# Kernel optimization log

Hardware: AMD Instinct MI355X
Metric: run time of the kernel (lower is better)

The kernel has to match this reference:

```python
import math
import jax, jax.numpy as jnp
from jax import lax

D_MODEL = 1024
BATCH = 16
SEQ = 4096
DEPTH = 4

GRID_W = 64
CTX_LEN = 256
HEAD_DIM = 64
ATTN_WIDTH = D_MODEL // 2
N_HEADS = ATTN_WIDTH // HEAD_DIM
KV_HEADS = N_HEADS // 4
Q_PER_KV = N_HEADS // KV_HEADS
KV_WIDTH = KV_HEADS * HEAD_DIM
WINDOW = 128
ATTN_BLOCK = WINDOW
ATTN_SCALE = HEAD_DIM ** -0.5
ROPE_BASE = 10000.0
ROPE_PAIRS = HEAD_DIM // 4
SSM_WIDTH = D_MODEL // 4
SSM_GROUP = 16
SSM_GROUPS = SSM_WIDTH // SSM_GROUP
SSM_STATE = 64
LOG_DT_MIN = math.log(1e-3)
LOG_DT_MAX = math.log(1e-1)
CONV_WIDTH = D_MODEL // 4
CONV_K = 3
MIX_WIDTH = ATTN_WIDTH + SSM_WIDTH + CONV_WIDTH
Q_END = ATTN_WIDTH
K_END = Q_END + KV_WIDTH
V_END = K_END + KV_WIDTH
U_END = V_END + SSM_WIDTH
GB_END = U_END + CONV_WIDTH
GC_END = GB_END + CONV_WIDTH
IN_COLS = GC_END + CONV_WIDTH
SPLITS = (Q_END, K_END, V_END, U_END, GB_END, GC_END)
D_FF = ((8 * D_MODEL // 3 + 127) // 128) * 128
MACARON = 0.5
N_MOD = 9
EPS = 1e-6
NEG_INF = -1e30


def _rms_norm(x, g):
    xf = x.astype(jnp.float32)
    xf = xf * lax.rsqrt(jnp.mean(xf * xf, axis=-1, keepdims=True) + EPS)
    return (xf * g.astype(jnp.float32)).astype(x.dtype)


def _modulate(x, g, shift, scale):
    return _rms_norm(x, g) * (1 + scale) + shift


def _gated_post(y, g, gate):
    return gate * _rms_norm(y, g)


def _swiglu(h, wg, wu, wd):
    return (jax.nn.silu(h @ wg) * (h @ wu)) @ wd


def _ffn_sublayer(x, m, s, g_pre, g_post, wg, wu, wd):
    h = _modulate(x, g_pre, m[:, 3 * s], m[:, 3 * s + 1])
    return _gated_post(_swiglu(h, wg, wu, wd), g_post, m[:, 3 * s + 2])


def _axial_rope_tables(length):
    rows = length // GRID_W
    row = jnp.repeat(jnp.arange(rows, dtype=jnp.float32), GRID_W)
    col = jnp.tile(jnp.arange(GRID_W, dtype=jnp.float32), rows)
    inv_freq = ROPE_BASE ** (-jnp.arange(ROPE_PAIRS, dtype=jnp.float32) / ROPE_PAIRS)
    ang = jnp.stack([row[:, None] * inv_freq, col[:, None] * inv_freq], axis=1)
    return jnp.cos(ang), jnp.sin(ang)


def _apply_rope(t, cos, sin):
    tf = t.astype(jnp.float32).reshape(t.shape[:-1] + (2, 2, ROPE_PAIRS))
    t1, t2 = tf[..., 0, :], tf[..., 1, :]
    cs, sn = cos[None, :, None], sin[None, :, None]
    out = jnp.stack([t1 * cs - t2 * sn, t2 * cs + t1 * sn], axis=-2)
    return out.reshape(t.shape).astype(t.dtype)


def _band(t, nb):
    b_, length = t.shape[:2]
    tp = jnp.pad(t, ((0, 0), (ATTN_BLOCK, ATTN_BLOCK), (0, 0), (0, 0)))
    return jnp.concatenate(
        [tp[:, o * ATTN_BLOCK:o * ATTN_BLOCK + length].reshape((b_, nb, ATTN_BLOCK) + t.shape[2:]) for o in range(3)],
        axis=2)


def _window_attention(q, k, v, kc, vc, sink):
    b_, length = q.shape[:2]
    nb = length // ATTN_BLOCK
    n_loc, n_ctx = 3 * ATTN_BLOCK, kc.shape[1]
    qb = (q * ATTN_SCALE).reshape(b_, nb, ATTN_BLOCK, KV_HEADS, Q_PER_KV, HEAD_DIM)
    kb, vb = _band(k, nb), _band(v, nb)
    s_loc = jnp.einsum('bnqkgd,bnjkd->bnkgqj', qb, kb).astype(jnp.float32)
    s_ctx = jnp.einsum('bnqkgd,bckd->bnkgqc', qb, kc).astype(jnp.float32)
    qi = jnp.arange(ATTN_BLOCK)[:, None]
    kj = jnp.arange(n_loc)[None, :]
    kpos = jnp.arange(nb)[:, None, None] * ATTN_BLOCK + kj[None] - ATTN_BLOCK
    valid = (jnp.abs(kj - ATTN_BLOCK - qi) <= WINDOW)[None] & (kpos >= 0) & (kpos < length)
    s_loc = jnp.where(valid[None, :, None, None], s_loc, NEG_INF)
    sink_l = jnp.broadcast_to(sink.astype(jnp.float32).reshape(1, 1, KV_HEADS, Q_PER_KV, 1, 1), s_loc.shape[:-1] + (1,))
    p = jax.nn.softmax(jnp.concatenate([s_loc, s_ctx, sink_l], axis=-1), axis=-1).astype(v.dtype)
    out = (jnp.einsum('bnkgqj,bnjkd->bnqkgd', p[..., :n_loc], vb)
           + jnp.einsum('bnkgqc,bckd->bnqkgd', p[..., n_loc:n_loc + n_ctx], vc))
    return out.reshape(b_, length, ATTN_WIDTH)


def _context_attention(qc, kc, vc, sink):
    b_, n_ctx = qc.shape[:2]
    qg = (qc * ATTN_SCALE).reshape(b_, n_ctx, KV_HEADS, Q_PER_KV, HEAD_DIM)
    s = jnp.einsum('bqkgd,bckd->bkgqc', qg, kc).astype(jnp.float32)
    sink_c = jnp.broadcast_to(sink.astype(jnp.float32).reshape(1, KV_HEADS, Q_PER_KV, 1, 1), s.shape[:-1] + (1,))
    p = jax.nn.softmax(jnp.concatenate([s, sink_c], axis=-1), axis=-1)[..., :n_ctx].astype(vc.dtype)
    return jnp.einsum('bkgqc,bckd->bqkgd', p, vc).reshape(b_, n_ctx, ATTN_WIDTH)


def _complex_combine(left, right):
    a1r, a1i, b1r, b1i = left
    a2r, a2i, b2r, b2i = right
    return (a2r * a1r - a2i * a1i,
            a2r * a1i + a2i * a1r,
            a2r * b1r - a2i * b1i + b2r,
            a2r * b1i + a2i * b1r + b2i)


def _zoh(lam_re, lam_im, log_step, b_re, b_im):
    lr, li = lam_re.astype(jnp.float32), lam_im.astype(jnp.float32)
    dt = jnp.exp(log_step.astype(jnp.float32))[:, None]
    mag = jnp.exp(lr * dt)
    ar, ai = mag * jnp.cos(li * dt), mag * jnp.sin(li * dt)
    den = lr * lr + li * li
    gr = ((ar - 1) * lr + ai * li) / den
    gi = (ai * lr - (ar - 1) * li) / den
    br, bi = b_re.astype(jnp.float32), b_im.astype(jnp.float32)
    bbr = gr[..., None] * br - gi[..., None] * bi
    bbi = gr[..., None] * bi + gi[..., None] * br
    return ar, ai, bbr, bbi


def _diag_scan(u, ar, ai, bbr, bbi, init, reverse):
    length = u.shape[1]
    bu_r = jnp.einsum('gph,blgh->blgp', bbr, u)
    bu_i = jnp.einsum('gph,blgh->blgp', bbi, u)
    if init is not None:
        ir, ii = init
        pos = length - 1 if reverse else 0
        bu_r = bu_r.at[:, pos].add(ar * ir - ai * ii)
        bu_i = bu_i.at[:, pos].add(ar * ii + ai * ir)
    a_r = jnp.broadcast_to(ar, (1, length) + ar.shape)
    a_i = jnp.broadcast_to(ai, (1, length) + ai.shape)
    _, _, s_r, s_i = lax.associative_scan(_complex_combine, (a_r, a_i, bu_r, bu_i), reverse=reverse, axis=1)
    return s_r, s_i


def _readout(cr, ci, sr, si):
    return jnp.einsum('ghp,blgp->blgh', cr, sr) - jnp.einsum('ghp,blgp->blgh', ci, si)


def _glu(y, w, b):
    g = jax.nn.gelu(y)
    return g * jax.nn.sigmoid(g @ w + b)


def _s5_mixer(u, uc, lam_re, lam_im, log_step, b_re, b_im, c_re, c_im, d_skip, w_glu, b_glu, ctx_out):
    b_, length, _ = u.shape
    n_ctx = uc.shape[1]
    uf = u.astype(jnp.float32).reshape(b_, length, SSM_GROUPS, SSM_GROUP)
    ucf = uc.astype(jnp.float32).reshape(b_, n_ctx, SSM_GROUPS, SSM_GROUP)
    d = d_skip.astype(jnp.float32).reshape(SSM_GROUPS, SSM_GROUP)
    y = d * uf
    yc = d * ucf if ctx_out else None
    for dirn in range(2):
        rev = dirn == 1
        ar, ai, bbr, bbi = _zoh(lam_re[dirn], lam_im[dirn], log_step[dirn], b_re[dirn], b_im[dirn])
        cr, ci = c_re[dirn].astype(jnp.float32), c_im[dirn].astype(jnp.float32)
        sc_r, sc_i = _diag_scan(ucf, ar, ai, bbr, bbi, None, rev)
        end = 0 if rev else -1
        s_r, s_i = _diag_scan(uf, ar, ai, bbr, bbi, (sc_r[:, end], sc_i[:, end]), rev)
        y = y + _readout(cr, ci, s_r, s_i)
        if ctx_out:
            yc = yc + _readout(cr, ci, sc_r, sc_i)
    out = _glu(y.reshape(b_, length, SSM_WIDTH).astype(u.dtype), w_glu, b_glu)
    out_c = _glu(yc.reshape(b_, n_ctx, SSM_WIDTH).astype(uc.dtype), w_glu, b_glu) if ctx_out else None
    return out, out_c


def _short_conv(t, w):
    tp = jnp.pad(t, ((0, 0), (1, 1), (0, 0)))
    return tp[:, :-2] * w[0] + tp[:, 1:-1] * w[1] + tp[:, 2:] * w[2]


def _token_mixer(h, hc, cos, sin, w_in, w_out, sink, lam_re, lam_im, log_step, b_re, b_im, c_re, c_im,
                 d_skip, w_glu, b_glu, conv_w, ctx_out):
    b_, length, _ = h.shape
    n_ctx = hc.shape[1]
    q, k, v, u, gb, gc, z = jnp.split(h @ w_in, SPLITS, axis=-1)
    q = _apply_rope(q.reshape(b_, length, N_HEADS, HEAD_DIM), cos, sin)
    k = _apply_rope(k.reshape(b_, length, KV_HEADS, HEAD_DIM), cos, sin)
    v = v.reshape(b_, length, KV_HEADS, HEAD_DIM)
    kc, vc, uc = jnp.split(hc @ w_in[:, Q_END:U_END], (KV_WIDTH, 2 * KV_WIDTH), axis=-1)
    kc = kc.reshape(b_, n_ctx, KV_HEADS, HEAD_DIM)
    vc = vc.reshape(b_, n_ctx, KV_HEADS, HEAD_DIM)
    attn = _window_attention(q, k, v, kc, vc, sink)
    ssm, ssm_c = _s5_mixer(u, uc, lam_re, lam_im, log_step, b_re, b_im, c_re, c_im, d_skip, w_glu, b_glu, ctx_out)
    conv = gb * _short_conv(gc * z, conv_w)
    y = jnp.concatenate([attn, ssm, conv], axis=-1) @ w_out
    if not ctx_out:
        return y, None
    qc = (hc @ w_in[:, :Q_END]).reshape(b_, n_ctx, N_HEADS, HEAD_DIM)
    gbc, gcc, zc = jnp.split(hc @ w_in[:, U_END:], (CONV_WIDTH, 2 * CONV_WIDTH), axis=-1)
    yc = jnp.concatenate([_context_attention(qc, kc, vc, sink), ssm_c, gbc * _short_conv(gcc * zc, conv_w)], axis=-1) @ w_out
    return y, yc


def setup_inputs(seed: int = 0) -> dict:
    key = jax.random.key(seed)
    ks = jax.random.split(key, 26)
    f32 = jnp.float32

    def nrm(k, shape, s):
        return jax.random.normal(k, shape, f32) * s

    sg = (DEPTH, 2, SSM_GROUPS, SSM_STATE)
    n_idx = jnp.arange(SSM_STATE, dtype=f32)
    return {
        'x': nrm(ks[0], (BATCH, SEQ, D_MODEL), 1.0),
        'c': nrm(ks[1], (BATCH, D_MODEL), 1.0),
        'ctx': nrm(ks[2], (BATCH, CTX_LEN, D_MODEL), 1.0),
        'c_ctx': nrm(ks[3], (D_MODEL,), 1.0),
        'w_ada': nrm(ks[4], (DEPTH, D_MODEL, N_MOD * D_MODEL), 0.5 * D_MODEL ** -0.5),
        'b_ada': nrm(ks[5], (DEPTH, N_MOD * D_MODEL), 0.02),
        'norm_pre': 1.0 + nrm(ks[6], (DEPTH, 3, D_MODEL), 0.02),
        'norm_post': 1.0 + nrm(ks[7], (DEPTH, 3, D_MODEL), 0.02),
        'ffn_w_gate': nrm(ks[8], (DEPTH, 2, D_MODEL, D_FF), D_MODEL ** -0.5),
        'ffn_w_up': nrm(ks[9], (DEPTH, 2, D_MODEL, D_FF), D_MODEL ** -0.5),
# ... rest of the reference not shown
```

## Files before the change

### kernel.hip

```cpp
#include <hip/hip_runtime.h>
#include <hip/hip_cooperative_groups.h>
#include <cstdio>
#include <cstdint>
namespace cg = cooperative_groups;

#define LAS __attribute__((address_space(3)))
typedef unsigned short bf16_t;
typedef short bf16x8 __attribute__((ext_vector_type(8)));
typedef short s16x4 __attribute__((ext_vector_type(4)));
typedef float f32x4 __attribute__((ext_vector_type(4)));
typedef float f32x16 __attribute__((ext_vector_type(16)));
typedef float f32x2 __attribute__((ext_vector_type(2)));
typedef __bf16 bf16x2_t __attribute__((ext_vector_type(2)));
typedef unsigned u32x4 __attribute__((ext_vector_type(4)));
typedef unsigned u32x2 __attribute__((ext_vector_type(2)));

constexpr int NB = 16, SEQL = 4096, NCTX = 256, DM = 1024, DEPTH = 4;
constexpr int ML = NB * SEQL;
constexpr int MC = NB * NCTX;
constexpr int MT = ML + MC;
constexpr int DFF = 2816, INC = 1792, NMOD = 9 * DM;
constexpr int NCHUNK = MT / 16;
constexpr int VTP = SEQL + NCTX;
constexpr float EPS = 1e-6f;
// ... 31 lines not shown
static_assert((size_t)MT * DFF * 2 <= 374 * MiB, "G fits");

__device__ __forceinline__ unsigned pk2(float lo, float hi) { f32x2 v = {lo, hi}; bf16x2_t b = __builtin_convertvector(v, bf16x2_t); return __builtin_bit_cast(unsigned, b); }
__device__ __forceinline__ unsigned short f2bf(float f) { unsigned u = __builtin_bit_cast(unsigned, f); return (unsigned short)((u + 0x7fffu + ((u >> 16) & 1u)) >> 16); }
__device__ __forceinline__ float bf2f(unsigned short b) { return __builtin_bit_cast(float, (unsigned)b << 16); }
__device__ __forceinline__ float silu_f(float g) { return g * __builtin_amdgcn_rcpf(1.0f + __builtin_amdgcn_exp2f(-g * LOG2E)); }
__device__ __forceinline__ float sigmoid_f(float g) { return __builtin_amdgcn_rcpf(1.0f + __builtin_amdgcn_exp2f(-g * LOG2E)); }
__device__ __forceinline__ float gelu_tanh_f(float y) { const float t = 0.7978845608028654f * (y + 0.044715f * y * y * y); return y * __builtin_amdgcn_rcpf(1.0f + __builtin_amdgcn_exp2f(-2.0f * LOG2E * t)); }
__device__ __forceinline__ float shx(float v, int lane, int o) { return __builtin_bit_cast(float, __builtin_amdgcn_ds_bpermute((lane ^ o) << 2, __builtin_bit_cast(int, v))); }
__device__ __forceinline__ float wave_sum(float v, int lane) {
#pragma unroll
    for (int o = 1; o < 64; o <<= 1) v += shx(v, lane, o);
    return v;
}
__device__ __forceinline__ float exp_f(float x) { return __builtin_amdgcn_exp2f(x * LOG2E); }

namespace pg8 {
constexpr int BM = 256, BK = 64, HALF = 128, HTB = HALF * BK * 2, STAGE_BYTES = 8 * HTB, NXCD = 8, WGM = 4;
__host__ __device__ __forceinline__ int lds_byte(int r, int c) { const int st = (r >> 4) * 2 + (c >> 5), rr = r & 15, cc = c & 31, ob = rr * 64 + cc * 2; return st * 1024 + (ob ^ (((ob >> 9) & 1) << 5)); }
__host__ __device__ __forceinline__ void stage_rc(int b, int& R, int& C) { const int st = b / 1024, sb = b % 1024, swz = sb ^ (((sb >> 9) & 1) << 5); R = (st >> 1) * 16 + swz / 64; C = (st & 1) * 32 + (swz % 64) / 2; }
__host__ __device__ __forceinline__ int perm32(int rho) { const int n = rho >> 4, i = rho & 15; return 8 * (i >> 2) + 4 * n + (i & 3); }

struct Unit { int pm, pn, z; };
struct Gemm { const bf16_t* A; const bf16_t* Bt; int M, N, K, lda, ldb; size_t zsA, zsB; int nz; };

struct StaticOrder {
    int nM, nN, nwg, G, c, nz;
    __device__ void init(int M, int N, int nz_, int G_, int c_) { nM = M / BM; nN = N / BM; nwg = nM * nN; G = G_; c = c_; nz = nz_; }
    __device__ bool next(int i, Unit& u) const {
        const long L = (long)i * G + c; if (L >= (long)nwg * nz) return false;
// ... 81 lines not shown
            PG8_BAR; PG8_WAIT_L(0); PG8_MMA(1, 0, At, B0); PG8_BAR; PG8_SCHED;
            PG8_STAGE(PG8_SB(0, 1), b2 + hstepB, voffB);
            PG8_WAIT_V(6); PG8_BAR; PG8_MMA(1, 1, At, B1); PG8_BAR;
            PG8_LDB(B0, 1, 0); PG8_SCHED; PG8_LDA(At, 1, 0); PG8_STAGE(PG8_SA(0, 1), a2 + hstepA, voffA);
            PG8_WAIT_L(8); PG8_BAR; PG8_WAIT_L(0); PG8_MMA(0, 0, At, B0); PG8_BAR; PG8_SCHED;
            PG8_LDB(B1, 1, 1); PG8_STAGE(PG8_SB(1, 0), b3, voffB);
            PG8_BAR; PG8_WAIT_L(0); PG8_MMA(0, 1, At, B1); PG8_BAR;
            PG8_LDA(At, 1, 1); PG8_STAGE(PG8_SA(1, 0), a3, voffA);
            PG8_BAR; PG8_WAIT_L(0); PG8_MMA(1, 0, At, B0); PG8_BAR; PG8_SCHED;
            PG8_STAGE(PG8_SB(1, 1), b3 + hstepB, voffB);
            PG8_WAIT_V(6); PG8_BAR; PG8_MMA(1, 1, At, B1); PG8_BAR;
            }
        }
        if constexpr (ALIGN_EPI) { if (wr == 0) PG8_BAR; }
        { const int lane_e = (int)__builtin_amdgcn_mbcnt_hi(~0u, __builtin_amdgcn_mbcnt_lo(~0u, 0u)); E(acc, cur, wr, wc, lane_e); }
        if (!has_next) break;
#pragma unroll
        for (int a = 0; a < 2; ++a)
#pragma unroll
            for (int b = 0; b < 2; ++b)
#pragma unroll
                for (int m = 0; m < 4; ++m)
#pragma unroll
                    for (int n = 0; n < 2; ++n) acc[a][b][m][n] = (f32x4){0.f, 0.f, 0.f, 0.f};
        cur = nxt; cA = nA; cB = nB; ++ui;
        if constexpr (ALIGN_EPI) { if (wr == 1) PG8_BAR; }
    }
    PG8_WAIT_V(0);
    if constexpr (!ALIGN_EPI) { if (wr == 0) PG8_BAR; }
    PG8_BAR;
#undef PG8_SA
#undef PG8_SB
#undef PG8_STAGE
#undef PG8_LDA
#undef PG8_LDB
#undef PG8_MMA
#undef PG8_WAIT_V
#undef PG8_WAIT_L
#undef PG8_BAR
#undef PG8_SCHED
}

typedef f32x4 Acc[2][2][4][2];

struct EpiSwiGLU {
    static constexpr bool PERM = true;
    bf16_t* G;
    __device__ __forceinline__ void operator()(const Acc& acc, const Unit& u, int wr, int wc, int lane) const {
        asm volatile("" : "+v"(lane)); const int fr = lane & 15, fq = lane >> 4;
        const int row0 = u.pm * BM + wr * 64 + fr, col0 = u.pn * 128 + wc * 32 + 8 * fq;
#pragma unroll
        for (int ai = 0; ai < 2; ++ai)
#pragma unroll
            for (int m = 0; m < 4; ++m) {
                const f32x4 g0 = acc[ai][0][m][0], g1 = acc[ai][0][m][1], u0 = acc[ai][1][m][0], u1 = acc[ai][1][m][1];
                u32x4 w;
                w.x = pk2(silu_f(g0[0]) * u0[0], silu_f(g0[1]) * u0[1]); w.y = pk2(silu_f(g0[2]) * u0[2], silu_f(g0[3]) * u0[3]);
                w.z = pk2(silu_f(g1[0]) * u1[0], silu_f(g1[1]) * u1[1]); w.w = pk2(silu_f(g1[2]) * u1[2], silu_f(g1[3]) * u1[3]);
                *(u32x4*)(G + (size_t)(row0 + ai * HALF + m * 16) * DFF + col0) = w;
            }
    }
};

struct EpiF32 {
    static constexpr bool PERM = false;
    float* Y; int ldc; size_t zs;
    __device__ __forceinline__ void operator()(const Acc& acc, const Unit& u, int wr, int wc, int lane) const {
        asm volatile("" : "+v"(lane)); const int fr = lane & 15, fq = lane >> 4;
        float* base = Y + (size_t)u.z * zs;
        const int row0 = u.pm * BM + wr * 64 + fr, col0 = u.pn * BM + wc * 32 + 4 * fq;
#pragma unroll
        for (int ai = 0; ai < 2; ++ai)
#pragma unroll
            for (int m = 0; m < 4; ++m) { float* rp = base + (size_t)(row0 + ai * HALF + m * 16) * ldc + col0;
#pragma unroll
                for (int bj = 0; bj < 2; ++bj)
#pragma unroll
                    for (int n = 0; n < 2; ++n) *(f32x4*)(rp + bj * HALF + n * 16) = acc[ai][bj][m][n]; }
    }
};

struct EpiBf16Y {
    static constexpr bool PERM = true;
    bf16_t* Y; bf16_t* Yz1;
    __device__ __forceinline__ void operator()(const Acc& acc, const Unit& u, int wr, int wc, int lane) const {
        asm volatile("" : "+v"(lane)); const int fr = lane & 15, fq = lane >> 4;
        const int row0 = u.pm * BM + wr * 64 + fr, col0 = u.pn * BM + wc * 32 + 8 * fq;
        bf16_t* Yb = u.z ? Yz1 : Y;
#pragma unroll
        for (int ai = 0; ai < 2; ++ai)
#pragma unroll
            for (int m = 0; m < 4; ++m) { bf16_t* rp = Yb + (size_t)(row0 + ai * HALF + m * 16) * DM + col0;
#pragma unroll
                for (int bj = 0; bj < 2; ++bj) { const f32x4 a0 = acc[ai][bj][m][0], a1 = acc[ai][bj][m][1];
                    *(u32x4*)(rp + bj * HALF) = (u32x4){pk2(a0[0], a0[1]), pk2(a0[2], a0[3]), pk2(a1[0], a1[1]), pk2(a1[2], a1[3])}; } }
    }
};

struct EpiWin {
    static constexpr bool PERM = false;
    bf16_t *Q, *Kb, *VT, *SSMA, *CZ; const f32x2* CS;
    __device__ __forceinline__ void operator()(const Acc& acc, const Unit& u, int wr, int wc, int lane) const {
        asm volatile("" : "+v"(lane)); const int fr = lane & 15, fq = lane >> 4;
        const int pn = u.pn; const bool isctx = u.pm >= (ML / BM);
        f32x4 cc = {1.f, 1.f, 1.f, 1.f}, ss = {0.f, 0.f, 0.f, 0.f};
#pragma unroll
        for (int ai = 0; ai < 2; ++ai)
#pragma unroll
            for (int m = 0; m < 4; ++m) {
                const int r = u.pm * BM + ai * HALF + wr * 64 + m * 16 + fr;
                int b, pos;
                if (!isctx) { b = r >> 12; pos = r & 4095; } else { const int rc = r - ML; b = rc >> 8; pos = rc & 255; }
                if (pn <= 2 && !isctx) {
                    const int v = (wc & 1) ? (pos & 63) : (pos >> 6);
                    const f32x2* t = CS + v * 16 + 4 * fq;
// ... 26 lines not shown
                    } else if (pn == 3) {
                        const int g0 = 8 * bj + 2 * wc;
                        bf16_t* p = SSMA + ((size_t)g0 * NCHUNK + (r >> 4)) * 512 + (r & 15) * 16 + 4 * fq;
                        *(u32x2*)p = (u32x2){pk2(a0[0], a0[1]), pk2(a0[2], a0[3])};
                        *(u32x2*)(p + (size_t)NCHUNK * 512) = (u32x2){pk2(a1[0], a1[1]), pk2(a1[2], a1[3])};
                    } else {
                        bf16_t* p = CZ + (size_t)r * 768 + (pn - 4) * 256 + cl;
                        *(u32x2*)p = (u32x2){pk2(a0[0], a0[1]), pk2(a0[2], a0[3])}; *(u32x2*)(p + 16) = (u32x2){pk2(a1[0], a1[1]), pk2(a1[2], a1[3])};
                    }
                }
            }
    }
};

struct EpiSsmOut {
    static constexpr bool PERM = false;
    bf16_t* YG;
    __device__ __forceinline__ void operator()(const Acc& acc, const Unit& u, int wr, int wc, int lane) const {
        asm volatile("" : "+v"(lane)); const int fr = lane & 15, fq = lane >> 4;
#pragma unroll
        for (int ai = 0; ai < 2; ++ai)
#pragma unroll
            for (int m = 0; m < 4; ++m) {
                const int r = u.pm * BM + ai * HALF + wr * 64 + m * 16 + fr;
#pragma unroll
                for (int bj = 0; bj < 2; ++bj)
#pragma unroll
                    for (int n = 0; n < 2; ++n) {
                        const int t = 8 * bj + 2 * wc + n; const f32x4 a = acc[ai][bj][m][n];
                        bf16_t* p = YG + (size_t)(r * 16 + t) * 256 + u.z * 16 + 4 * fq;
                        *(u32x2*)p = (u32x2){pk2(gelu_tanh_f(a[0]), gelu_tanh_f(a[1])), pk2(gelu_tanh_f(a[2]), gelu_tanh_f(a[3]))};
                    }
            }
    }
};

struct EpiGlu {
    static constexpr bool PERM = true;
    const bf16_t* YG; const float* bias; bf16_t* MIX;
    __device__ __forceinline__ void operator()(const Acc& acc, const Unit& u, int wr, int wc, int lane) const {
        asm volatile("" : "+v"(lane)); const int fr = lane & 15, fq = lane >> 4;
        const int row0 = u.pm * BM + wr * 64 + fr;
#pragma unroll
        for (int bj = 0; bj < 2; ++bj) {
            const int col0 = bj * HALF + wc * 32 + 8 * fq;
            const f32x4 b0 = *(const f32x4*)(bias + col0), b1 = *(const f32x4*)(bias + col0 + 4);
#pragma unroll
            for (int ai = 0; ai < 2; ++ai)
#pragma unroll
                for (int m = 0; m < 4; ++m) {
                    const size_t r = (size_t)(row0 + ai * HALF + m * 16);
                    const u32x4 gv = *(const u32x4*)(YG + r * 256 + col0);
                    const f32x4 a0 = acc[ai][bj][m][0] + b0, a1 = acc[ai][bj][m][1] + b1;
                    float gg[8];
                    gg[0] = bf2f((unsigned short)(gv.x & 0xffff)); gg[1] = bf2f((unsigned short)(gv.x >> 16)); gg[2] = bf2f((unsigned short)(gv.y & 0xffff)); gg[3] = bf2f((unsigned short)(gv.y >> 16));
                    gg[4] = bf2f((unsigned short)(gv.z & 0xffff)); gg[5] = bf2f((unsigned short)(gv.z >> 16)); gg[6] = bf2f((unsigned short)(gv.w & 0xffff)); gg[7] = bf2f((unsigned short)(gv.w >> 16));
                    u32x4 w;
                    w.x = pk2(gg[0] * sigmoid_f(a0[0]), gg[1] * sigmoid_f(a0[1])); w.y = pk2(gg[2] * sigmoid_f(a0[2]), gg[3] * sigmoid_f(a0[3]));
                    w.z = pk2(gg[4] * sigmoid_f(a1[0]), gg[5] * sigmoid_f(a1[1])); w.w = pk2(gg[6] * sigmoid_f(a1[2]), gg[7] * sigmoid_f(a1[3]));
                    *(u32x4*)(MIX + r * 1024 + 512 + col0) = w;
                }
        }
    }
};
}

constexpr int NWAVES = 8, NTHR = 512;
constexpr int NPHASES = 3 + 13 * DEPTH;
constexpr int LDS_BYTES = 147456;
struct Args { const float* in[25]; float* out; unsigned char* ws; int ph_lo, ph_hi; };

typedef __attribute__((address_space(4))) const Args CArgs;
struct InView { CArgs* ap; __device__ __forceinline__ const float* operator[](int i) const { return ap->in[i]; } };
struct Ctx {
    LAS unsigned char* lds;
    int tid, lane, wave, G, bid;
    InView in;
    float* out; unsigned char* ws;
};

__device__ __forceinline__ float* xrow_ptr(const Ctx& F, int r) { return r < ML ? F.out + (size_t)r * DM : (float*)(F.ws + WS_XC) + (size_t)(r - ML) * DM; }

__device__ __forceinline__ void transpose_item(const float* W, int Nsrc, int k0, int n0, bf16_t* WT, int Kd, int drow0, LAS float* scr, int lane) {
#pragma unroll 8
    for (int i = 0; i < 32; ++i) { const int kk = 2 * i + (lane >> 5); scr[kk * 33 + (lane & 31)] = W[(size_t)(k0 + kk) * Nsrc + n0 + (lane & 31)]; }
    asm volatile("s_waitcnt lgkmcnt(0)" ::: "memory");
    const int c = lane & 7;
// ... 46 lines not shown
            r -= I_GU * 16;
            if (r < I_D * 8) { const int ls = r / I_D; r %= I_D; const int kb = r / 32, nb = r % 32;
                transpose_item(F.in[10] + (size_t)ls * DFF * DM, DM, kb * 64, nb * 32, WD + (size_t)ls * DM * DFF, DFF, nb * 32, scr, F.lane); continue; }
            r -= I_D * 8;
            if (r < I_IN * 4) { const int l = r / I_IN; r %= I_IN; const int kb = r / 56, nb = r % 56;
                transpose_item(F.in[11] + (size_t)l * DM * INC, INC, kb * 64, nb * 32, WIN + (size_t)l * INC * DM, DM, nb * 32, scr, F.lane); continue; }
            r -= I_IN * 4;
            if (r < I_OUT * 4) { const int l = r / I_OUT; r %= I_OUT; const int kb = r / 32, nb = r % 32;
                transpose_item(F.in[12] + (size_t)l * DM * DM, DM, kb * 64, nb * 32, WOUT + (size_t)l * DM * DM, DM, nb * 32, scr, F.lane); continue; }
            r -= I_OUT * 4;
            { const int l = r / I_GLU; r %= I_GLU; const int kb = r / 8, nb = r % 8;
                transpose_item(F.in[22] + (size_t)l * 256 * 256, 256, kb * 64, nb * 32, WGLU + (size_t)l * 256 * 256, 256, nb * 32, scr, F.lane); }
        }
    }
    const int gt = F.bid * NTHR + F.tid;
    if (gt < 1024) {
        const int v = gt >> 4, i = gt & 15;
        const float inv = __builtin_amdgcn_exp2f(-13.287712379549449f * (float)i * 0.0625f);
        float rev = (float)v * inv * 0.15915494309189535f; rev -= __builtin_rintf(rev);
        ((f32x2*)(F.ws + WS_CS))[gt] = (f32x2){__builtin_amdgcn_cosf(rev), __builtin_amdgcn_sinf(rev)};
    }
    if (gt >= 1024 && gt < 1024 + 8192) {
        const int id = gt - 1024, ldg = id >> 6, p = id & 63;
        const float lr = F.in[14][id], li = F.in[15][id]; const float dt = exp_f(F.in[16][ldg]);
        f32x2* AP = (f32x2*)(F.ws + WS_APOW) + (size_t)ldg * 17 * 64 + p;
        float a1r = 1.f, a1i = 0.f;
        for (int n = 0; n <= 16; ++n) {
            const float mag = exp_f((float)n * lr * dt);
            double a = (double)n * (double)li * (double)dt * 0.15915494309189535; a -= rint(a);
            const float rev = (float)a; const float cr = mag * __builtin_amdgcn_cosf(rev), ci = mag * __builtin_amdgcn_sinf(rev);
// ... 366 lines not shown
    extern __shared__ __attribute__((aligned(16))) unsigned char lds_raw[];
    cg::grid_group grid = cg::this_grid();
    Ctx F;
    F.lds = (LAS unsigned char*)lds_raw;
    const int wave_s = __builtin_amdgcn_readfirstlane((int)threadIdx.x >> 6);
#if !MK_MULTI
    {
        volatile LAS unsigned* st0 = (volatile LAS unsigned*)(F.lds + LDS_BARST_OFF);
        if (threadIdx.x == 0) { st0[0] = 0u; st0[1] = 0u; (void)xb_add((unsigned*)(args.ws + WS_BAR) + XB_XCNT(xb_xcc_id()), 1u); }
        __syncthreads();
    }
#endif
    const int lo = args.ph_lo, hi = args.ph_hi < NPHASES ? args.ph_hi : NPHASES;
    for (int ph2 = 2 * lo; ph2 < 2 * hi; ++ph2) {
        const int ph = ph2 >> 1;
        if (ph2 & 1) { if (ph < 3 || !((PROBE_DUP >> ((ph - 3) % 13)) & 1)) continue; }
        const bool seam = ph2 > 2 * lo;
        { CArgs* ap_ = (CArgs*)__builtin_amdgcn_kernarg_segment_ptr(); asm volatile("" : "+s"(ap_)); F.in.ap = ap_; F.out = ap_->out; F.ws = ap_->ws; }
        { int l_ = (int)__builtin_amdgcn_mbcnt_hi(~0u, __builtin_amdgcn_mbcnt_lo(~0u, 0u)); asm volatile("" : "+v"(l_)); int w_ = wave_s, b_ = blockIdx.x, g_ = gridDim.x; asm volatile("" : "+s"(w_), "+s"(b_), "+s"(g_));
          F.lane = l_; F.wave = w_; F.tid = w_ * 64 + l_; F.bid = b_; F.G = g_; }
        if (seam) {
            if (ph == 1 && !(ph2 & 1)) grid.sync();
            else { XcdBarrier xb; xb.bar = (unsigned*)(F.ws + WS_BAR); xb.x = xb_xcc_id(); xb.st = (volatile LAS unsigned*)(F.lds + LDS_BARST_OFF); xcd_barrier(xb, F.tid); }
        }
        bf16_t* H = (bf16_t*)(F.ws + WS_H); bf16_t* Gh = (bf16_t*)(F.ws + WS_G); float* Y = (float*)(F.ws + WS_Y);
        const float* MOD = (const float*)(F.ws + WS_MOD);
        if (ph == 0) { phase_prologue(F); continue; }
        if (ph == 1) { phase_prologue2(F); continue; }
        if (ph == 2) { phase_prologue3(F); phase_rowwise(F, true, false, false, true, MT, 0.f, nullptr, nullptr, 0, F.in[6] + 0, MOD, 0, 1); continue; }
        const int q = ph - 3, l = q / 13, kind = q % 13;
        const bool lastl = (l == DEPTH - 1);
        const float* modl = MOD + (size_t)l * 17 * NMOD;
        const float* npre = F.in[6] + (size_t)l * 3 * DM; const float* npost = F.in[7] + (size_t)l * 3 * DM;
        if (kind == 0 || kind == 10) {
            const int s = kind == 0 ? 0 : 1; const int Mff = (lastl && s == 1) ? ML : MT;
            pg8::Gemm g{H, (const bf16_t*)(F.ws + WS_WGU) + (size_t)(l * 2 + s) * 5632 * DM, Mff, 5632, DM, DM, DM, 0, 0, 1};
            pg8::StaticOrder S; S.init(Mff, 5632, 1, F.G, F.bid);
            pg8::EpiSwiGLU E{Gh};
            pg8::gemm_phase<pg8::EpiSwiGLU, true, true, false>(F.lds, F.tid, g, S, E);
        } else if (kind == 1 || kind == 11) {
            const int s = kind == 1 ? 0 : 1; const int Mff = (lastl && s == 1) ? ML : MT;
            pg8::Gemm g{Gh, (const bf16_t*)(F.ws + WS_WD) + (size_t)(l * 2 + s) * DM * DFF, Mff, DM, DFF, DFF, DFF, 0, 0, 1};
            pg8::StaticOrder S; S.init(ML, DM, 1, F.G, F.bid);
            pg8::EpiBf16Y E{(bf16_t*)Y, nullptr};
            pg8::gemm_phase<pg8::EpiBf16Y, true, true, false>(F.lds, F.tid, g, S, E);
            if (Mff == MT) {
                pg8::Gemm g2{Gh + (size_t)ML * DFF, g.Bt, MC, DM, DFF / 2, DFF, DFF, (size_t)(DFF / 2) * 2, (size_t)(DFF / 2) * 2, 2};
                pg8::StaticOrder S2; S2.init(MC, DM, 2, F.G, F.bid);
                pg8::EpiBf16Y E2{(bf16_t*)Y + (size_t)ML * DM, (bf16_t*)(F.ws + WS_Y2)};
                pg8::gemm_phase<pg8::EpiBf16Y, true, true, true>(F.lds, F.tid, g2, S2, E2);
            }
        } else if (kind == 2) {
            phase_rowwise(F, false, true, true, true, MT, 0.5f, npost, modl, 2, npre + DM, modl, 3, 4);
        } else if (kind == 3) {
            pg8::Gemm g{H, (const bf16_t*)(F.ws + WS_WIN) + (size_t)l * INC * DM, MT, INC, DM, DM, DM, 0, 0, 1};
            pg8::StaticOrder S; S.init(MT, INC, 1, F.G, F.bid);
            pg8::EpiWin E{(bf16_t*)(F.ws + WS_Q), (bf16_t*)(F.ws + WS_K), (bf16_t*)(F.ws + WS_VT), (bf16_t*)(F.ws + WS_SSMA), (bf16_t*)(F.ws + WS_CZ), (const f32x2*)(F.ws + WS_CS)};
            pg8::gemm_phase<pg8::EpiWin, true, true, false>(F.lds, F.tid, g, S, E);
        } else if (kind == 4) {
            {
            pg8::Gemm g{(const bf16_t*)(F.ws + WS_SSMA), (const bf16_t*)(F.ws + WS_SST) + (size_t)l * 16 * 256 * 256, NCHUNK, 256, 256, 512, 256, (size_t)NCHUNK * 512 * 2, (size_t)256 * 256 * 2, 16};
            pg8::StaticOrder S; S.init(NCHUNK, 256, 16, F.G, F.bid);
            pg8::EpiF32 E{(float*)(F.ws + WS_SL), 256, (size_t)NCHUNK * 256};
            pg8::gemm_phase<pg8::EpiF32, true, true, true>(F.lds, F.tid, g, S, E);
            }
            __syncthreads();
            if (F.bid & 1) { phase_conv(F, l, lastl ? ML : MT); phase_attn(F, l, lastl); }
            else { phase_attn(F, l, lastl); phase_conv(F, l, lastl ? ML : MT); }
        } else if (kind == 5) {
            phase_scan(F, l);
        } else if (kind == 6) {
            pg8::Gemm g{(const bf16_t*)(F.ws + WS_SSMA), (const bf16_t*)(F.ws + WS_SOUT) + (size_t)l * 16 * 256 * 512, NCHUNK, 256, 512, 512, 512, (size_t)NCHUNK * 512 * 2, (size_t)256 * 512 * 2, 16};
            pg8::StaticOrder S; S.init(NCHUNK, 256, 16, F.G, F.bid);
            pg8::EpiSsmOut E{(bf16_t*)(F.ws + WS_YG)};
            pg8::gemm_phase<pg8::EpiSsmOut, true, true, true>(F.lds, F.tid, g, S, E);
        } else if (kind == 7) {
            const int Mg = lastl ? ML : MT;
            pg8::Gemm g{(const bf16_t*)(F.ws + WS_YG), (const bf16_t*)(F.ws + WS_WGLU) + (size_t)l * 256 * 256, Mg, 256, 256, 256, 256, 0, 0, 1};
            pg8::StaticOrder S; S.init(Mg, 256, 1, F.G, F.bid);
            pg8::EpiGlu E{(const bf16_t*)(F.ws + WS_YG), F.in[23] + l * 256, H};
            pg8::gemm_phase<pg8::EpiGlu, true, true, false>(F.lds, F.tid, g, S, E);
        } else if (kind == 8) {
            const int Mg = lastl ? ML : MT;
            pg8::Gemm g{H, (const bf16_t*)(F.ws + WS_WOUT) + (size_t)l * DM * DM, Mg, DM, DM, DM, DM, 0, 0, 1};
            pg8::StaticOrder S; S.init(Mg, DM, 1, F.G, F.bid);
            pg8::EpiBf16Y E{(bf16_t*)Y, nullptr};
            pg8::gemm_phase<pg8::EpiBf16Y, true, true, false>(F.lds, F.tid, g, S, E);
        } else if (kind == 9) {
            phase_rowwise(F, false, true, false, true, lastl ? ML : MT, 1.0f, npost + DM, modl, 5, npre + 2 * DM, modl, 6, 7);
        } else {
            phase_rowwise(F, false, true, !lastl, !lastl, lastl ? ML : MT, 0.5f, npost + 2 * DM, modl, 8, lastl ? npre : npre + 3 * DM, lastl ? modl : modl + 17 * NMOD, 0, 1);
        }
    }
}

extern "C" void kernel_launch(void* const* d_in, const int* in_sizes, int n_in, void* d_out, int out_size, void* d_ws, size_t ws_size, hipStream_t stream) {
    static int grid = 0;
    if (grid == 0) {
        if (n_in != 25 || out_size != ML * DM || ws_size < WS_END) { fprintf(stderr, "kernel_launch: unexpected shapes: n_in %d out %d ws %zu\n", n_in, out_size, ws_size); grid = -1; return; }
        int dev = 0, cus = 0, per_cu = 0;
        hipGetDevice(&dev); hipDeviceGetAttribute(&cus, hipDeviceAttributeMultiprocessorCount, dev);
        if (hipFuncSetAttribute((const void*)fwd_megakernel, hipFuncAttributeMaxDynamicSharedMemorySize, LDS_BYTES) != hipSuccess) { fprintf(stderr, "kernel_launch: hipFuncSetAttribute failed\n"); grid = -1; return; }
        if (hipOccupancyMaxActiveBlocksPerMultiprocessor(&per_cu, (const void*)fwd_megakernel, NTHR, LDS_BYTES) != hipSuccess || per_cu < 1) { fprintf(stderr, "kernel_launch: occupancy query says %d\n", per_cu); per_cu = 1; }
        (void)hipGetLastError();
        grid = cus * per_cu;
        fprintf(stderr, "kernel_launch: grid %d (cus %d x %d)\n", grid, cus, per_cu);
// ... 16 lines not shown
```

Before: 13.80 ms.

## Fuse residual rowwise norm phases into down/out GEMMs via dynamic work queue

```diff
diff --git a/kernel.hip b/kernel.hip
--- a/kernel.hip
+++ b/kernel.hip
@@ -69,6 +69,118 @@
     return v;
 }
 __device__ __forceinline__ float exp_f(float x) { return __builtin_amdgcn_exp2f(x * LOG2E); }
+
+struct Args { const float* in[25]; float* out; unsigned char* ws; int ph_lo, ph_hi; };
+typedef __attribute__((address_space(4))) const Args CArgs;
+#define RLXA __ATOMIC_RELAXED, __HIP_MEMORY_SCOPE_AGENT
+constexpr size_t WS_CTL = 195 * MiB + 262144;
+constexpr int LDS_FLAG_OFF = 131072;
+constexpr int Q_CNT = 0, Q_QUEUE = 320, Q_TAIL = 640, Q_HEAD = 704, Q_SLOT_WORDS = 1024;
+
+__device__ __forceinline__ void rowwise_quarter(CArgs* ap, int l, int which, bool y2, int pm, int quarter, int wid, int lane) {
+    unsigned char* ws = ap->ws; float* outp = ap->out;
+    const bf16_t* Y = (const bf16_t*)(ws + WS_Y); bf16_t* H = (bf16_t*)(ws + WS_H);
+    const float* modg = (const float*)(ws + WS_MOD) + (size_t)l * 17 * NMOD;
+    const float* npost = ap->in[7] + (size_t)l * 3 * DM + which * DM;
+    const bool write_h = !(which == 2 && l == DEPTH - 1);
+    const int lh = (which == 2 && l < DEPTH - 1) ? l + 1 : l;
+    const float* modh = (const float*)(ws + WS_MOD) + (size_t)lh * 17 * NMOD;
+    const float* npre = ap->in[6] + (size_t)lh * 3 * DM + (which == 2 ? 0 : (which + 1) * DM);
+    const int shift_idx = which == 2 ? 0 : 3 * (which + 1);
+    const float fac = which == 1 ? 1.0f : 0.5f;
+    const int b17 = pm < (ML / 256) ? (pm >> 4) : 16;
+    const bool add2 = y2 && pm >= (ML / 256);
+    f32x4 ca[4], cb[4], cc[4];
+#pragma unroll
+    for (int j = 0; j < 4; ++j) { const int c0 = 4 * lane + 256 * j;
+        ca[j] = *(const f32x4*)(npost + c0) * *(const f32x4*)(modg + (size_t)b17 * NMOD + (2 + 3 * which) * DM + c0) * fac;
+        cb[j] = *(const f32x4*)(npre + c0) * (*(const f32x4*)(modh + (size_t)b17 * NMOD + (shift_idx + 1) * DM + c0) + 1.0f);
+        cc[j] = *(const f32x4*)(modh + (size_t)b17 * NMOD + shift_idx * DM + c0); }
+    constexpr int NR = 2;
+    for (int i = 0; i < 8; i += NR) {
+        const int r0 = pm * 256 + quarter * 64 + wid * 8 + i;
+        f32x4 xv[NR][4], yv[NR][4]; float* xr[NR];
+#pragma unroll
+        for (int k = 0; k < NR; ++k) { const int r = r0 + k; xr[k] = r < ML ? outp + (size_t)r * DM : (float*)(ws + WS_XC) + (size_t)(r - ML) * DM;
+#pragma unroll
+            for (int j = 0; j < 4; ++j) {
+                const u32x2 w = __builtin_nontemporal_load((const u32x2*)(Y + (size_t)r * DM + 4 * lane + 256 * j));
+                yv[k][j] = (f32x4){bf2f((unsigned short)(w.x & 0xffff)), bf2f((unsigned short)(w.x >> 16)), bf2f((unsigned short)(w.y & 0xffff)), bf2f((unsigned short)(w.y >> 16))};
+                xv[k][j] = __builtin_nontemporal_load((const f32x4*)(xr[k] + 4 * lane + 256 * j)); }
+            if (add2) {
+#pragma unroll
+                for (int j = 0; j < 4; ++j) { const u32x2 w = __builtin_nontemporal_load((const u32x2*)((const bf16_t*)(ws + WS_Y2) + (size_t)(r - ML) * DM + 4 * lane + 256 * j));
+                    yv[k][j] = yv[k][j] + (f32x4){bf2f((unsigned short)(w.x & 0xffff)), bf2f((unsigned short)(w.x >> 16)), bf2f((unsigned short)(w.y & 0xffff)), bf2f((unsigned short)(w.y >> 16))}; }
+            } }
+        float rs[NR], rs2[NR];
+#pragma unroll
+        for (int k = 0; k < NR; ++k) { float s = 0.f;
+#pragma unroll
+            for (int j = 0; j < 4; ++j) s += (yv[k][j][0] * yv[k][j][0] + yv[k][j][1] * yv[k][j][1]) + (yv[k][j][2] * yv[k][j][2] + yv[k][j][3] * yv[k][j][3]);
+            rs[k] = s; }
+#pragma unroll
+        for (int o = 1; o < 64; o <<= 1) {
+#pragma unroll
+            for (int k = 0; k < NR; ++k) rs[k] += shx(rs[k], lane, o);
+        }
+#pragma unroll
+        for (int k = 0; k < NR; ++k) {
+            const float r1 = __builtin_amdgcn_rsqf(rs[k] * (1.0f / DM) + EPS);
+            float s2 = 0.f;
+#pragma unroll
+            for (int j = 0; j < 4; ++j) { xv[k][j] = xv[k][j] + ca[j] * (yv[k][j] * r1); __builtin_nontemporal_store(xv[k][j], (f32x4*)(xr[k] + 4 * lane + 256 * j));
+                s2 += (xv[k][j][0] * xv[k][j][0] + xv[k][j][1] * xv[k][j][1]) + (xv[k][j][2] * xv[k][j][2] + xv[k][j][3] * xv[k][j][3]); }
+            rs2[k] = s2;
+        }
+        if (write_h) {
+#pragma unroll
+            for (int o = 1; o < 64; o <<= 1) {
+#pragma unroll
+                for (int k = 0; k < NR; ++k) rs2[k] += shx(rs2[k], lane, o);
+            }
+#pragma unroll
+            for (int k = 0; k < NR; ++k) {
+                const float r2 = __builtin_amdgcn_rsqf(rs2[k] * (1.0f / DM) + EPS);
+#pragma unroll
+                for (int j = 0; j < 4; ++j) { const f32x4 hv = (xv[k][j] * r2) * cb[j] + cc[j];
+                    *(u32x2*)(H + (size_t)(r0 + k) * DM + 4 * lane + 256 * j) = (u32x2){pk2(hv[0], hv[1]), pk2(hv[2], hv[3])}; }
+            }
+        }
+    }
+}
+constexpr int LDS_PEND_OFF = LDS_FLAG_OFF + 4;
+__device__ __forceinline__ int rowq_step(unsigned* ctl, int total, LAS int* pend) {
+    int p = *pend;
+    if (p == -1) { const unsigned h = __hip_atomic_fetch_add(ctl + Q_HEAD, 1u, RLXA); p = ((int)h < total) ? (int)h : -2; }
+    int item = -1;
+    if (p >= 0) { const unsigned qe = __hip_atomic_load(ctl + Q_QUEUE + (p >> 2), RLXA); if (qe != 0u) { item = (int)(((qe - 1u) << 2) | ((unsigned)p & 3u)); p = -1; } }
+    *pend = p;
+    return item;
+}
+__device__ __forceinline__ void rowq_drain(LAS unsigned char* lds, unsigned* ctl, int total, CArgs* ap, int l, int which, bool y2, int tid, int wid) {
+    LAS int* lflag = (LAS int*)(lds + LDS_FLAG_OFF); LAS int* pend = (LAS int*)(lds + LDS_PEND_OFF);
+    for (;;) {
+        __builtin_amdgcn_s_barrier();
+        if (tid == 0) {
+            int item = -1; int p = *pend;
+            if (p == -1) { const unsigned h = __hip_atomic_fetch_add(ctl + Q_HEAD, 1u, RLXA); p = ((int)h < total) ? (int)h : -2; }
+            if (p >= 0) {
+                unsigned qe = 0u, spins = 0u;
+                for (;;) { qe = __hip_atomic_load(ctl + Q_QUEUE + (p >> 2), RLXA); if (qe != 0u) break; __builtin_amdgcn_s_sleep(16); if (++spins > (1u << 21)) break; }
+                if (qe != 0u) { item = (int)(((qe - 1u) << 2) | ((unsigned)p & 3u)); p = -1; } else p = -2;
+            }
+            *pend = p;
+            if (item >= 0) { __builtin_amdgcn_fence(__ATOMIC_ACQUIRE, "agent"); asm volatile("s_waitcnt vmcnt(0)" ::: "memory"); }
+            *lflag = item;
+        }
+        asm volatile("s_waitcnt lgkmcnt(0)" ::: "memory");
+        __builtin_amdgcn_s_barrier();
+        const int it = __builtin_amdgcn_readfirstlane(*lflag);
+        if (it < 0) break;
+        int lane = (int)__builtin_amdgcn_mbcnt_hi(~0u, __builtin_amdgcn_mbcnt_lo(~0u, 0u)); asm volatile("" : "+v"(lane));
+        rowwise_quarter(ap, l, which, y2, it >> 2, it & 3, wid, lane);
+    }
+}
 
 namespace pg8 {
 constexpr int BM = 256, BK = 64, HALF = 128, HTB = HALF * BK * 2, STAGE_BYTES = 8 * HTB, NXCD = 8, WGM = 4;
@@ -180,6 +292,7 @@
         }
         if constexpr (ALIGN_EPI) { if (wr == 0) PG8_BAR; }
         { const int lane_e = (int)__builtin_amdgcn_mbcnt_hi(~0u, __builtin_amdgcn_mbcnt_lo(~0u, 0u)); E(acc, cur, wr, wc, lane_e); }
+        if constexpr (Epi::HAS_DONE) E.done(cur, lds, tid, wid);
         if (!has_next) break;
 #pragma unroll
         for (int a = 0; a < 2; ++a)
@@ -210,7 +323,7 @@
 typedef f32x4 Acc[2][2][4][2];
 
 struct EpiSwiGLU {
-    static constexpr bool PERM = true;
+    static constexpr bool PERM = true, HAS_DONE = false;
     bf16_t* G;
     __device__ __forceinline__ void operator()(const Acc& acc, const Unit& u, int wr, int wc, int lane) const {
         asm volatile("" : "+v"(lane)); const int fr = lane & 15, fq = lane >> 4;
@@ -229,7 +342,7 @@
 };
 
 struct EpiF32 {
-    static constexpr bool PERM = false;
+    static constexpr bool PERM = false, HAS_DONE = false;
     float* Y; int ldc; size_t zs;
     __device__ __forceinline__ void operator()(const Acc& acc, const Unit& u, int wr, int wc, int lane) const {
         asm volatile("" : "+v"(lane)); const int fr = lane & 15, fq = lane >> 4;
@@ -247,7 +360,7 @@
 };
 
 struct EpiBf16Y {
-    static constexpr bool PERM = true;
+    static constexpr bool PERM = true, HAS_DONE = false;
     bf16_t* Y; bf16_t* Yz1;
     __device__ __forceinline__ void operator()(const Acc& acc, const Unit& u, int wr, int wc, int lane) const {
         asm volatile("" : "+v"(lane)); const int fr = lane & 15, fq = lane >> 4;
@@ -263,8 +376,44 @@
     }
 };
 
+struct EpiBf16YQ {
+    static constexpr bool PERM = true, HAS_DONE = true;
+    bf16_t* Y; bf16_t* Yz1; unsigned* ctl; CArgs* ap; int pm_off, need, total, l, which; bool y2;
+    __device__ __forceinline__ void operator()(const Acc& acc, const Unit& u, int wr, int wc, int lane) const {
+        asm volatile("" : "+v"(lane)); const int fr = lane & 15, fq = lane >> 4;
+        const int row0 = u.pm * BM + wr * 64 + fr, col0 = u.pn * BM + wc * 32 + 8 * fq;
+        bf16_t* Yb = u.z ? Yz1 : Y;
+#pragma unroll
+        for (int ai = 0; ai < 2; ++ai)
+#pragma unroll
+            for (int m = 0; m < 4; ++m) { bf16_t* rp = Yb + (size_t)(row0 + ai * HALF + m * 16) * DM + col0;
+#pragma unroll
+                for (int bj = 0; bj < 2; ++bj) { const f32x4 a0 = acc[ai][bj][m][0], a1 = acc[ai][bj][m][1];
+                    *(u32x4*)(rp + bj * HALF) = (u32x4){pk2(a0[0], a0[1]), pk2(a0[2], a0[3]), pk2(a1[0], a1[1]), pk2(a1[2], a1[3])}; } }
+    }
+    __device__ __forceinline__ void done(const Unit& u, LAS unsigned char* lds, int tid, int wid) const {
+        asm volatile("s_waitcnt vmcnt(0)" ::: "memory");
+        __builtin_amdgcn_s_barrier();
+        LAS int* lflag = (LAS int*)(lds + LDS_FLAG_OFF);
+        if (tid == 0) {
+            __builtin_amdgcn_fence(__ATOMIC_RELEASE, "agent");
+            asm volatile("s_waitcnt vmcnt(0)" ::: "memory");
+            const int pmg = pm_off + u.pm;
+            const unsigned old = __hip_atomic_fetch_add(ctl + Q_CNT + pmg, 1u, RLXA);
+            if (old + 1u == (unsigned)need) { const unsigned slot = __hip_atomic_fetch_add(ctl + Q_TAIL, 1u, RLXA); __hip_atomic_store(ctl + Q_QUEUE + slot, (unsigned)pmg + 1u, RLXA); }
+            const int item = rowq_step(ctl, total, (LAS int*)(lds + LDS_PEND_OFF));
+            if (item >= 0) { __builtin_amdgcn_fence(__ATOMIC_ACQUIRE, "agent"); asm volatile("s_waitcnt vmcnt(0)" ::: "memory"); }
+            *lflag = item;
+        }
+        asm volatile("s_waitcnt lgkmcnt(0)" ::: "memory");
+        __builtin_amdgcn_s_barrier();
+        const int it = __builtin_amdgcn_readfirstlane(*lflag);
+        if (it >= 0) { int lane = (int)__builtin_amdgcn_mbcnt_hi(~0u, __builtin_amdgcn_mbcnt_lo(~0u, 0u)); asm volatile("" : "+v"(lane)); rowwise_quarter(ap, l, which, y2, it >> 2, it & 3, wid, lane); }
+    }
+};
+
 struct EpiWin {
-    static constexpr bool PERM = false;
+    static constexpr bool PERM = false, HAS_DONE = false;
     bf16_t *Q, *Kb, *VT, *SSMA, *CZ; const f32x2* CS;
     __device__ __forceinline__ void operator()(const Acc& acc, const Unit& u, int wr, int wc, int lane) const {
         asm volatile("" : "+v"(lane)); const int fr = lane & 15, fq = lane >> 4;
@@ -321,7 +470,7 @@
 };
 
 struct EpiSsmOut {
-    static constexpr bool PERM = false;
+    static constexpr bool PERM = false, HAS_DONE = false;
     bf16_t* YG;
     __device__ __forceinline__ void operator()(const Acc& acc, const Unit& u, int wr, int wc, int lane) const {
         asm volatile("" : "+v"(lane)); const int fr = lane & 15, fq = lane >> 4;
@@ -343,7 +492,7 @@
 };
 
 struct EpiGlu {
-    static constexpr bool PERM = true;
+    static constexpr bool PERM = true, HAS_DONE = false;
     const bf16_t* YG; const float* bias; bf16_t* MIX;
     __device__ __forceinline__ void operator()(const Acc& acc, const Unit& u, int wr, int wc, int lane) const {
         asm volatile("" : "+v"(lane)); const int fr = lane & 15, fq = lane >> 4;
@@ -373,11 +522,9 @@
 }
 
 constexpr int NWAVES = 8, NTHR = 512;
-constexpr int NPHASES = 3 + 13 * DEPTH;
+constexpr int NPHASES = 3 + 10 * DEPTH;
 constexpr int LDS_BYTES = 147456;
-struct Args { const float* in[25]; float* out; unsigned char* ws; int ph_lo, ph_hi; };
-
-typedef __attribute__((address_space(4))) const Args CArgs;
+
 struct InView { CArgs* ap; __device__ __forceinline__ const float* operator[](int i) const { return ap->in[i]; } };
 struct Ctx {
     LAS unsigned char* lds;
@@ -454,6 +601,7 @@
         }
     }
     const int gt = F.bid * NTHR + F.tid;
+    if (gt < 12 * Q_SLOT_WORDS) ((unsigned*)(F.ws + WS_CTL))[gt] = 0u;
     if (gt < 1024) {
         const int v = gt >> 4, i = gt & 15;
         const float inv = __builtin_amdgcn_exp2f(-13.287712379549449f * (float)i * 0.0625f);
@@ -850,7 +998,7 @@
     const int lo = args.ph_lo, hi = args.ph_hi < NPHASES ? args.ph_hi : NPHASES;
     for (int ph2 = 2 * lo; ph2 < 2 * hi; ++ph2) {
         const int ph = ph2 >> 1;
-        if (ph2 & 1) { if (ph < 3 || !((PROBE_DUP >> ((ph - 3) % 13)) & 1)) continue; }
+        if (ph2 & 1) { if (ph < 3 || !((PROBE_DUP >> ((ph - 3) % 10)) & 1)) continue; }
         const bool seam = ph2 > 2 * lo;
         { CArgs* ap_ = (CArgs*)__builtin_amdgcn_kernarg_segment_ptr(); asm volatile("" : "+s"(ap_)); F.in.ap = ap_; F.out = ap_->out; F.ws = ap_->ws; }
         { int l_ = (int)__builtin_amdgcn_mbcnt_hi(~0u, __builtin_amdgcn_mbcnt_lo(~0u, 0u)); asm volatile("" : "+v"(l_)); int w_ = wave_s, b_ = blockIdx.x, g_ = gridDim.x; asm volatile("" : "+s"(w_), "+s"(b_), "+s"(g_));
@@ -864,36 +1012,38 @@
         if (ph == 0) { phase_prologue(F); continue; }
         if (ph == 1) { phase_prologue2(F); continue; }
         if (ph == 2) { phase_prologue3(F); phase_rowwise(F, true, false, false, true, MT, 0.f, nullptr, nullptr, 0, F.in[6] + 0, MOD, 0, 1); continue; }
-        const int q = ph - 3, l = q / 13, kind = q % 13;
+        const int q = ph - 3, l = q / 10, kind = q % 10;
         const bool lastl = (l == DEPTH - 1);
-        const float* modl = MOD + (size_t)l * 17 * NMOD;
-        const float* npre = F.in[6] + (size_t)l * 3 * DM; const float* npost = F.in[7] + (size_t)l * 3 * DM;
-        if (kind == 0 || kind == 10) {
+        unsigned* CTL = (unsigned*)(F.ws + WS_CTL);
+        if (kind == 0 || kind == 8) {
             const int s = kind == 0 ? 0 : 1; const int Mff = (lastl && s == 1) ? ML : MT;
             pg8::Gemm g{H, (const bf16_t*)(F.ws + WS_WGU) + (size_t)(l * 2 + s) * 5632 * DM, Mff, 5632, DM, DM, DM, 0, 0, 1};
             pg8::StaticOrder S; S.init(Mff, 5632, 1, F.G, F.bid);
             pg8::EpiSwiGLU E{Gh};
             pg8::gemm_phase<pg8::EpiSwiGLU, true, true, false>(F.lds, F.tid, g, S, E);
-        } else if (kind == 1 || kind == 11) {
-            const int s = kind == 1 ? 0 : 1; const int Mff = (lastl && s == 1) ? ML : MT;
+        } else if (kind == 1 || kind == 9) {
+            const int s = kind == 1 ? 0 : 1; const int Mff = (lastl && s == 1) ? ML : MT; const int which = s ? 2 : 0;
+            const bool split = (Mff == MT); const int total = 4 * (Mff / 256);
+            unsigned* ctl = CTL + (l * 3 + which) * Q_SLOT_WORDS;
+            if (F.tid == 0) *(LAS int*)(F.lds + LDS_PEND_OFF) = -1;
+            __syncthreads();
             pg8::Gemm g{Gh, (const bf16_t*)(F.ws + WS_WD) + (size_t)(l * 2 + s) * DM * DFF, Mff, DM, DFF, DFF, DFF, 0, 0, 1};
             pg8::StaticOrder S; S.init(ML, DM, 1, F.G, F.bid);
-            pg8::EpiBf16Y E{(bf16_t*)Y, nullptr};
-            pg8::gemm_phase<pg8::EpiBf16Y, true, true, false>(F.lds, F.tid, g, S, E);
-            if (Mff == MT) {
+            pg8::EpiBf16YQ E{(bf16_t*)Y, nullptr, ctl, F.in.ap, 0, 4, total, l, which, split};
+            pg8::gemm_phase<pg8::EpiBf16YQ, true, true, false>(F.lds, F.tid, g, S, E);
+            if (split) {
                 pg8::Gemm g2{Gh + (size_t)ML * DFF, g.Bt, MC, DM, DFF / 2, DFF, DFF, (size_t)(DFF / 2) * 2, (size_t)(DFF / 2) * 2, 2};
                 pg8::StaticOrder S2; S2.init(MC, DM, 2, F.G, F.bid);
-                pg8::EpiBf16Y E2{(bf16_t*)Y + (size_t)ML * DM, (bf16_t*)(F.ws + WS_Y2)};
-                pg8::gemm_phase<pg8::EpiBf16Y, true, true, true>(F.lds, F.tid, g2, S2, E2);
-            }
+                pg8::EpiBf16YQ E2{(bf16_t*)Y + (size_t)ML * DM, (bf16_t*)(F.ws + WS_Y2), ctl, F.in.ap, ML / 256, 8, total, l, which, split};
+                pg8::gemm_phase<pg8::EpiBf16YQ, true, true, true>(F.lds, F.tid, g2, S2, E2);
+            }
+            rowq_drain(F.lds, ctl, total, F.in.ap, l, which, split, F.tid, F.wave);
         } else if (kind == 2) {
-            phase_rowwise(F, false, true, true, true, MT, 0.5f, npost, modl, 2, npre + DM, modl, 3, 4);
-        } else if (kind == 3) {
             pg8::Gemm g{H, (const bf16_t*)(F.ws + WS_WIN) + (size_t)l * INC * DM, MT, INC, DM, DM, DM, 0, 0, 1};
             pg8::StaticOrder S; S.init(MT, INC, 1, F.G, F.bid);
             pg8::EpiWin E{(bf16_t*)(F.ws + WS_Q), (bf16_t*)(F.ws + WS_K), (bf16_t*)(F.ws + WS_VT), (bf16_t*)(F.ws + WS_SSMA), (bf16_t*)(F.ws + WS_CZ), (const f32x2*)(F.ws + WS_CS)};
             pg8::gemm_phase<pg8::EpiWin, true, true, false>(F.lds, F.tid, g, S, E);
-        } else if (kind == 4) {
+        } else if (kind == 3) {
             {
             pg8::Gemm g{(const bf16_t*)(F.ws + WS_SSMA), (const bf16_t*)(F.ws + WS_SST) + (size_t)l * 16 * 256 * 256, NCHUNK, 256, 256, 512, 256, (size_t)NCHUNK * 512 * 2, (size_t)256 * 256 * 2, 16};
             pg8::StaticOrder S; S.init(NCHUNK, 256, 16, F.G, F.bid);
@@ -903,29 +1053,29 @@
             __syncthreads();
             if (F.bid & 1) { phase_conv(F, l, lastl ? ML : MT); phase_attn(F, l, lastl); }
             else { phase_attn(F, l, lastl); phase_conv(F, l, lastl ? ML : MT); }
+        } else if (kind == 4) {
+            phase_scan(F, l);
         } else if (kind == 5) {
-            phase_scan(F, l);
-        } else if (kind == 6) {
             pg8::Gemm g{(const bf16_t*)(F.ws + WS_SSMA), (const bf16_t*)(F.ws + WS_SOUT) + (size_t)l * 16 * 256 * 512, NCHUNK, 256, 512, 512, 512, (size_t)NCHUNK * 512 * 2, (size_t)256 * 512 * 2, 16};
             pg8::StaticOrder S; S.init(NCHUNK, 256, 16, F.G, F.bid);
             pg8::EpiSsmOut E{(bf16_t*)(F.ws + WS_YG)};
             pg8::gemm_phase<pg8::EpiSsmOut, true, true, true>(F.lds, F.tid, g, S, E);
-        } else if (kind == 7) {
+        } else if (kind == 6) {
             const int Mg = lastl ? ML : MT;
             pg8::Gemm g{(const bf16_t*)(F.ws + WS_YG), (const bf16_t*)(F.ws + WS_WGLU) + (size_t)l * 256 * 256, Mg, 256, 256, 256, 256, 0, 0, 1};
             pg8::StaticOrder S; S.init(Mg, 256, 1, F.G, F.bid);
             pg8::EpiGlu E{(const bf16_t*)(F.ws + WS_YG), F.in[23] + l * 256, H};
             pg8::gemm_phase<pg8::EpiGlu, true, true, false>(F.lds, F.tid, g, S, E);
-        } else if (kind == 8) {
-            const int Mg = lastl ? ML : MT;
+        } else {
+            const int Mg = lastl ? ML : MT; const int total = 4 * (Mg / 256);
+            unsigned* ctl = CTL + (l * 3 + 1) * Q_SLOT_WORDS;
+            if (F.tid == 0) *(LAS int*)(F.lds + LDS_PEND_OFF) = -1;
+            __syncthreads();
             pg8::Gemm g{H, (const bf16_t*)(F.ws + WS_WOUT) + (size_t)l * DM * DM, Mg, DM, DM, DM, DM, 0, 0, 1};
             pg8::StaticOrder S; S.init(Mg, DM, 1, F.G, F.bid);
-            pg8::EpiBf16Y E{(bf16_t*)Y, nullptr};
-            pg8::gemm_phase<pg8::EpiBf16Y, true, true, false>(F.lds, F.tid, g, S, E);
-        } else if (kind == 9) {
-            phase_rowwise(F, false, true, false, true, lastl ? ML : MT, 1.0f, npost + DM, modl, 5, npre + 2 * DM, modl, 6, 7);
-        } else {
-            phase_rowwise(F, false, true, !lastl, !lastl, lastl ? ML : MT, 0.5f, npost + 2 * DM, modl, 8, lastl ? npre : npre + 3 * DM, lastl ? modl : modl + 17 * NMOD, 0, 1);
+            pg8::EpiBf16YQ E{(bf16_t*)Y, nullptr, ctl, F.in.ap, 0, 4, total, l, 1, false};
+            pg8::gemm_phase<pg8::EpiBf16YQ, true, true, false>(F.lds, F.tid, g, S, E);
+            rowq_drain(F.lds, ctl, total, F.in.ap, l, 1, false, F.tid, F.wave);
         }
     }
 }
```

New measurement: 13.63 ms. No clear change (-1.2%).
